# Kernel tuning notes

Measured on AMD Instinct MI355X. Metric: run time of the kernel, lower is better.

## Reference

```python
import math
import jax, jax.numpy as jnp
from jax import lax

D_MODEL = 2048
BATCH = 1
SEQ = 8192
DEPTH = 4

HEAD_DIM = 128
N_HEADS_A = 8
N_HEADS_B = 8
Q_BLOCK = 128
MOBA_BLOCK = 256
MOBA_TOPK = 3
MOBA_Q_CHUNK = 64
N_BUCKETS = 32
MAX_DISTANCE = 128
MLA_HEADS = 16
MLA_Q_RANK = 512
MLA_KV_RANK = 512
MLA_NOPE = 128
MLA_ROPE = 64
MLA_V = 128
ROPE_THETA = 10000.0
D_FF = -(-8 * D_MODEL // (3 * 256)) * 256
DEEPNORM_ALPHA = (2 * DEPTH) ** 0.25
DEEPNORM_BETA = (8 * DEPTH) ** -0.25
N_EVEN = (DEPTH + 1) // 2
N_ODD = DEPTH // 2

DA = N_HEADS_A * HEAD_DIM
DB = N_HEADS_B * HEAD_DIM
AB_SPLITS = (DA, 2 * DA, 3 * DA, 3 * DA + N_HEADS_A,
             3 * DA + N_HEADS_A + DB, 3 * DA + N_HEADS_A + 2 * DB)
AB_IN = 3 * DA + N_HEADS_A + 3 * DB
AB_OUT = DA + DB
MLA_IN = MLA_Q_RANK + MLA_KV_RANK + MLA_ROPE


def layer_norm(x, g, b, eps=1e-5):
    xf = x.astype(jnp.float32)
    mu = jnp.mean(xf, axis=-1, keepdims=True)
    var = jnp.mean(jnp.square(xf - mu), axis=-1, keepdims=True)
    return ((xf - mu) * lax.rsqrt(var + eps)).astype(x.dtype) * g + b


def rms_norm(x, g, eps=1e-6):
    xf = x.astype(jnp.float32)
    return (xf * lax.rsqrt(jnp.mean(jnp.square(xf), axis=-1, keepdims=True) + eps)).astype(x.dtype) * g


def t5_bucket(rel):
    n = jnp.maximum(rel, 0)
    max_exact = N_BUCKETS // 2
    nf = jnp.maximum(n, 1).astype(jnp.float32)
    large = max_exact + (jnp.log(nf / max_exact) / math.log(MAX_DISTANCE / max_exact)
                         * (N_BUCKETS - max_exact)).astype(jnp.int32)
    large = jnp.minimum(large, N_BUCKETS - 1)
    return jnp.where(n < max_exact, n, large)


def rope_tables(S, dtype):
    inv = ROPE_THETA ** (-jnp.arange(0, MLA_ROPE, 2, dtype=jnp.float32) / MLA_ROPE)
    ang = jnp.arange(S, dtype=jnp.float32)[:, None] * inv[None, :]
    return jnp.cos(ang).astype(dtype), jnp.sin(ang).astype(dtype)


def apply_rope(x, cos, sin):
    x1, x2 = jnp.split(x, 2, axis=-1)
    c = cos[None, :, None, :]
    s = sin[None, :, None, :]
    return jnp.concatenate([x1 * c - x2 * s, x1 * s + x2 * c], axis=-1)


def causal_attention(q, k, v, log_decay=None):
    B, S, H, Dq = q.shape
    Dv = v.shape[-1]
    scale = Dq ** -0.5
    kpos = jnp.arange(S)
    cT = None if log_decay is None else jnp.cumsum(log_decay, axis=1).transpose(0, 2, 1)

    def block(i):
        start = i * Q_BLOCK
        qb = lax.dynamic_slice_in_dim(q, start, Q_BLOCK, axis=1)
        qpos = start + jnp.arange(Q_BLOCK)
        s = jnp.einsum('bqhd,bkhd->bhqk', qb, k, preferred_element_type=jnp.float32) * scale
        if cT is not None:
            cq = lax.dynamic_slice_in_dim(cT, start, Q_BLOCK, axis=2)
            s = s + (cq[..., :, None] - cT[..., None, :])
        s = jnp.where(qpos[:, None] >= kpos[None, :], s, -jnp.inf)
        p = jax.nn.softmax(s, axis=-1).astype(v.dtype)
        return jnp.einsum('bhqk,bkhd->bqhd', p, v)

    out = lax.map(block, jnp.arange(S // Q_BLOCK))
    return out.transpose(1, 0, 2, 3, 4).reshape(B, S, H, Dv)


def moba_attention(q, k, v, rel_bias):
    B, S, H, D = q.shape
    nb = -(-S // MOBA_BLOCK)
    pad = nb * MOBA_BLOCK - S
    kp = jnp.pad(k, ((0, 0), (0, pad), (0, 0), (0, 0)))
    vp = jnp.pad(v, ((0, 0), (0, pad), (0, 0), (0, 0)))
    kbt = kp.reshape(B, nb, MOBA_BLOCK, H, D).transpose(0, 3, 1, 2, 4)
    vbt = vp.reshape(B, nb, MOBA_BLOCK, H, D).transpose(0, 3, 1, 2, 4)
    k_mean = jnp.mean(kbt.astype(jnp.float32), axis=3)
    topk = min(MOBA_TOPK, nb)
    scale = D ** -0.5
    offs = jnp.arange(MOBA_BLOCK)
    bias_t = rel_bias.T.astype(jnp.float32)
    bi = jnp.arange(B)[:, None, None, None]
    hi = jnp.arange(H)[None, :, None, None]
    hi5 = jnp.arange(H)[None, :, None, None, None]

    def chunk(i):
        start = i * MOBA_Q_CHUNK
        qc = lax.dynamic_slice_in_dim(q, start, MOBA_Q_CHUNK, axis=1)
        qpos = start + jnp.arange(MOBA_Q_CHUNK)
        own = start // MOBA_BLOCK
        g = jnp.einsum('bqhd,bhnd->bhqn', qc.astype(jnp.float32), k_mean)
        g = jnp.where(jnp.arange(nb) < own, g, -jnp.inf)
        _, sel = lax.top_k(g, topk)
        valid = sel < own
        k_sel = kbt[bi, hi, sel]
        v_sel = vbt[bi, hi, sel]
        s_sel = jnp.einsum('bqhd,bhqnkd->bhqnk', qc, k_sel,
                           preferred_element_type=jnp.float32) * scale
        kpos_sel = sel[..., None] * MOBA_BLOCK + offs
        rel_sel = qpos[None, None, :, None, None] - kpos_sel
        s_sel = s_sel + bias_t[hi5, t5_bucket(rel_sel)]
        s_sel = jnp.where(valid[..., None], s_sel, -jnp.inf)
        k_own = lax.dynamic_slice_in_dim(kp, own * MOBA_BLOCK, MOBA_BLOCK, axis=1)
        v_own = lax.dynamic_slice_in_dim(vp, own * MOBA_BLOCK, MOBA_BLOCK, axis=1)
        rel_own = qpos[:, None] - (own * MOBA_BLOCK + offs)[None, :]
        s_own = jnp.einsum('bqhd,bkhd->bhqk', qc, k_own,
                           preferred_element_type=jnp.float32) * scale
        s_own = s_own + bias_t[:, t5_bucket(rel_own)][None]
        s_own = jnp.where(rel_own >= 0, s_own, -jnp.inf)
        s_all = jnp.concatenate(
            [s_sel.reshape(B, H, MOBA_Q_CHUNK, topk * MOBA_BLOCK), s_own], axis=-1)
        p = jax.nn.softmax(s_all, axis=-1).astype(v.dtype)
        p_sel = p[..., :topk * MOBA_BLOCK].reshape(B, H, MOBA_Q_CHUNK, topk, MOBA_BLOCK)
        p_own = p[..., topk * MOBA_BLOCK:]
        return (jnp.einsum('bhqnk,bhqnkd->bqhd', p_sel, v_sel)
                + jnp.einsum('bhqk,bkhd->bqhd', p_own, v_own))

    out = lax.map(chunk, jnp.arange(S // MOBA_Q_CHUNK))
    return out.transpose(1, 0, 2, 3, 4).reshape(B, S, H, D)


def fox_moba_mixer(x, w_in, b_f, w_out, rel_bias):
    B, S, _ = x.shape
    h = x @ w_in
    qa, ka, va, fa, qb, kb, vb = jnp.split(h, AB_SPLITS, axis=-1)
    shp_a = (B, S, N_HEADS_A, HEAD_DIM)
    shp_b = (B, S, N_HEADS_B, HEAD_DIM)
    log_f = jax.nn.log_sigmoid((fa + b_f).astype(jnp.float32))
    ya = causal_attention(qa.reshape(shp_a), ka.reshape(shp_a), va.reshape(shp_a), log_f)
    yb = moba_attention(qb.reshape(shp_b), kb.reshape(shp_b), vb.reshape(shp_b), rel_bias)
    y = jnp.concatenate([ya.reshape(B, S, DA), yb.reshape(B, S, DB)], axis=-1)
    return y @ w_out


def mla_mixer(x, w_in, q_norm_g, kv_norm_g, w_uq, w_ukv, w_out, cos, sin):
    B, S, _ = x.shape
    h = x @ w_in
    cq, ckv, k_rope = jnp.split(h, (MLA_Q_RANK, MLA_Q_RANK + MLA_KV_RANK), axis=-1)
    cq = rms_norm(cq, q_norm_g)
    ckv = rms_norm(ckv, kv_norm_g)
    q = (cq @ w_uq).reshape(B, S, MLA_HEADS, MLA_NOPE + MLA_ROPE)
    kv = (ckv @ w_ukv).reshape(B, S, MLA_HEADS, MLA_NOPE + MLA_V)
    q_nope, q_rope = jnp.split(q, (MLA_NOPE,), axis=-1)
    k_nope, v = jnp.split(kv, (MLA_NOPE,), axis=-1)
    q_rope = apply_rope(q_rope, cos, sin)
    k_rope = apply_rope(k_rope[:, :, None, :], cos, sin)
    q = jnp.concatenate([q_nope, q_rope], axis=-1)
    k = jnp.concatenate(
        [k_nope, jnp.broadcast_to(k_rope, (B, S, MLA_HEADS, MLA_ROPE))], axis=-1)
    y = causal_attention(q, k, v)
    return y.reshape(B, S, MLA_HEADS * MLA_V) @ w_out


def swiglu(x, w_gate, w_up, w_down):
    return (jax.nn.silu(x @ w_gate) * (x @ w_up)) @ w_down


def setup_inputs(seed: int = 0) -> dict:
    key = jax.random.key(seed)
    ks = jax.random.split(key, 16)
    f32 = jnp.float32

    def w(k, shape, fan_in, gain=1.0):
        return jax.random.normal(k, shape, f32) * (gain * fan_in ** -0.5)

    x = jax.random.normal(ks[0], (BATCH, SEQ, D_MODEL), f32)
    ab_w_in = w(ks[1], (N_EVEN, D_MODEL, AB_IN), D_MODEL)
    ab_forget_bias = 3.0 + 0.1 * jax.random.normal(ks[2], (N_EVEN, N_HEADS_A), f32)
    ab_w_out = w(ks[3], (N_EVEN, AB_OUT, D_MODEL), AB_OUT, DEEPNORM_BETA)
    rel_bias = 0.2 * jax.random.normal(ks[4], (N_BUCKETS, N_HEADS_B), f32)
    mla_w_in = w(ks[5], (N_ODD, D_MODEL, MLA_IN), D_MODEL)
    mla_q_norm = 1.0 + 0.02 * jax.random.normal(ks[6], (N_ODD, MLA_Q_RANK), f32)
    mla_kv_norm = 1.0 + 0.02 * jax.random.normal(ks[7], (N_ODD, MLA_KV_RANK), f32)
    mla_w_uq = w(ks[8], (N_ODD, MLA_Q_RANK, MLA_HEADS * (MLA_NOPE + MLA_ROPE)), MLA_Q_RANK)
    mla_w_ukv = w(ks[9], (N_ODD, MLA_KV_RANK, MLA_HEADS * (MLA_NOPE + MLA_V)), MLA_KV_RANK)
    mla_w_out = w(ks[10], (N_ODD, MLA_HEADS * MLA_V, D_MODEL), MLA_HEADS * MLA_V, DEEPNORM_BETA)
    ffn_w_gate = w(ks[11], (DEPTH, D_MODEL, D_FF), D_MODEL)
    ffn_w_up = w(ks[12], (DEPTH, D_MODEL, D_FF), D_MODEL)
    ffn_w_down = w(ks[13], (DEPTH, D_FF, D_MODEL), D_FF, DEEPNORM_BETA)
    ln_g = 1.0 + 0.02 * jax.random.normal(ks[14], (DEPTH, 2, D_MODEL), f32)
    ln_b = 0.02 * jax.random.normal(ks[15], (DEPTH, 2, D_MODEL), f32)
    return {"x": x, "ab_w_in": ab_w_in, "ab_forget_bias": ab_forget_bias,
            "ab_w_out": ab_w_out, "rel_bias": rel_bias, "mla_w_in": mla_w_in,
            "mla_q_norm": mla_q_norm, "mla_kv_norm": mla_kv_norm, "mla_w_uq": mla_w_uq,
            "mla_w_ukv": mla_w_ukv, "mla_w_out": mla_w_out, "ffn_w_gate": ffn_w_gate,
            "ffn_w_up": ffn_w_up, "ffn_w_down": ffn_w_down, "ln_g": ln_g, "ln_b": ln_b}


def reference(x, ab_w_in, ab_forget_bias, ab_w_out, rel_bias, mla_w_in, mla_q_norm,
              mla_kv_norm, mla_w_uq, mla_w_ukv, mla_w_out, ffn_w_gate, ffn_w_up,
              ffn_w_down, ln_g, ln_b):
    S = x.shape[1]
    cos, sin = rope_tables(S, x.dtype)
    for layer in range(DEPTH):
        j = layer // 2
        if layer % 2 == 0:
            y = fox_moba_mixer(x, ab_w_in[j], ab_forget_bias[j], ab_w_out[j], rel_bias)
        else:
            y = mla_mixer(x, mla_w_in[j], mla_q_norm[j], mla_kv_norm[j], mla_w_uq[j],
                          mla_w_ukv[j], mla_w_out[j], cos, sin)
        x = layer_norm(DEEPNORM_ALPHA * x + y, ln_g[layer, 0], ln_b[layer, 0])
        y = swiglu(x, ffn_w_gate[layer], ffn_w_up[layer], ffn_w_down[layer])
        x = layer_norm(DEEPNORM_ALPHA * x + y, ln_g[layer, 1], ln_b[layer, 1])
    return x
```

## Files before the change

### kernel.hip

```cpp
#include <hip/hip_runtime.h>
#include <hip/hip_cooperative_groups.h>
#include <hip/hip_bf16.h>
#include <cstdio>
#include <cstdint>
#include <cmath>
namespace pg8 {
__device__ __forceinline__ int tid_opq() { int t = threadIdx.x; asm volatile("" : "+v"(t)); return t; }
#define PG8_LAS __attribute__((address_space(3)))
typedef unsigned short bf16_t;
typedef short bf16x8 __attribute__((ext_vector_type(8)));
typedef float f32x4 __attribute__((ext_vector_type(4)));
typedef unsigned u32x4 __attribute__((ext_vector_type(4)));
constexpr int BM = 256, BK = 64, HALF = 128, HTB = HALF * BK * 2  , STAGE_BYTES = 8 * HTB, NXCD = 8, WGM = 8;

__host__ __device__ __forceinline__ int lds_byte(int r, int c) { const int st = (r >> 4) * 2 + (c >> 5), rr = r & 15, cc = c & 31, ob = rr * 64 + cc * 2; return st * 1024 + (ob ^ (((ob >> 9) & 1) << 5)); }
__host__ __device__ __forceinline__ void stage_rc(int b, int& R, int& C) { const int st = b / 1024, sb = b % 1024, swz = sb ^ (((sb >> 9) & 1) << 5); R = (st >> 1) * 16 + swz / 64; C = (st & 1) * 32 + (swz % 64) / 2; }
__host__ __device__ __forceinline__ int perm32(int rho) { const int n = rho >> 4, i = rho & 15; return 8 * (i >> 2) + 4 * n + (i & 3); }

struct Unit { int pm, pn; };
struct Gemm { const bf16_t* A; const bf16_t* Bt; int M, N, K; };

struct StaticOrder {
    int nM, nN, nwg, G, c;
    __host__ __device__ void init(int M, int N, int G_, int c_) { nM = M / BM; nN = N / BM; nwg = nM * nN; G = G_; c = c_; }
// ... 380 lines not shown
        for (int j = 0; j < 4; ++j) { const f32x4 a = *(const f32x4*)(ck + 8 * j), b = *(const f32x4*)(ck + 32 + 8 * j);
#pragma unroll
            for (int i = 0; i < 4; ++i) { p0[4 * j + i] += cqs - a[i]; p1[4 * j + i] += cqs - b[i]; } }
    } else if constexpr (MODE == 1) {
        const bool sel = (selbits >> (kb >> 8)) & 1u;
        if (qlo - (kb + 63) >= 128) {
            const float bb = C.b31;
#pragma unroll
            for (int r = 0; r < 16; ++r) { p0[r] += bb; p1[r] += bb; }
        } else {
            const int dq = qlo + r32 - kb - 4 * hi;
#pragma unroll
            for (int r = 0; r < 16; ++r) { const int c = (r & 3) + 8 * (r >> 2);
                int r0 = dq - c, r1 = dq - c - 32; r0 = r0 < 0 ? 0 : (r0 > 128 ? 128 : r0); r1 = r1 < 0 ? 0 : (r1 > 128 ? 128 : r1);
                p0[r] += C.tab[r0]; p1[r] += C.tab[r1]; }
        }
        if (!sel) { const float NEG = -__builtin_inff();
#pragma unroll
            for (int r = 0; r < 16; ++r) { p0[r] = NEG; p1[r] = NEG; } }
    }
}
#define ROW(p, k0, rr) ((p) + (size_t)((k0) + (rr)) * D + sc)
#define VMW() asm volatile("s_waitcnt vmcnt(0)" ::: "memory")
#define VMWN(n) asm volatile("s_waitcnt vmcnt(%0)" :: "i"(n) : "memory")
#define RLOAD(k0) do { if constexpr (MODE == 2) S.st_r = *reinterpret_cast<const bf16x8*>(C.K2 + (size_t)((k0) + (tid >> 3)) * 64 + (tid & 7) * 8); } while (0)
#define SLOAD_H(Kp, Vp, k0) do { S.st_v0 = load8<bf16>(ROW(Vp, k0, sr)); S.st_v1 = load8<bf16>(ROW(Vp, k0, 32 + sr));              \
                         S.st_k0 = load8<bf16>(ROW(Kp, k0, sr)); S.st_k1 = load8<bf16>(ROW(Kp, k0, 32 + sr)); RLOAD(k0); } while (0)
#define SWRITE_HK(bf) do { *(bf16x8*)(K_lds + (bf) * SHM_K + kws) = S.st_k0; *(bf16x8*)(K_lds + (bf) * SHM_K + kws + 32 * 256) = S.st_k1; \
                           if constexpr (MODE == 2) *(bf16x8*)(R_lds + (bf) * SHM_R + rws) = S.st_r; } while (0)
#define SWRITE_HV(bf) do { *(bf16x8*)(V_lds + (bf) * SHM_V + vst0) = S.st_v0; *(bf16x8*)(V_lds + (bf) * SHM_V + vst1) = S.st_v1; } while (0)
#define SWRITE_H(bf) do { SWRITE_HV(bf); SWRITE_HK(bf); } while (0)
template <int MODE>
__device__ __forceinline__ void att_prime(const Ref& cur, const Ctx& C, char* lds, Seam& S) {
    const int tid = pg8::tid_opq(), wid = __builtin_amdgcn_readfirstlane(tid >> 6), lane = tid & 63, r32 = lane & 31, hi = lane >> 5;
    const int sr = tid >> 4, sc = (tid & 15) * 8, kws = KSWZ(sr, sc * 2), rws = RSWZ(tid >> 3, tid & 7); char* K_lds = lds + 2 * SHM_V; char* R_lds = lds + LDS_R;
#pragma unroll
    for (int d0 = 0; d0 < 4; ++d0) S.qr[d0] = load8<bf16>(cur.Q + (size_t)(wid * QBLK + r32) * D + d0 * 16 + hi * 8);
    SLOAD_H(cur.K, cur.V, 0); VMW(); SWRITE_HK(0);
    __syncthreads();
}
template <int MODE>
__device__ __forceinline__ void att_block(const Ref& cur, const Ref& nxt, const Ctx& C, char* lds, Seam& S) {
    constexpr int MLA = (MODE == 2) ? 1 : 0;
    constexpr bool SK = false;
    constexpr int W = 0x7fffffff;
    const int tid = pg8::tid_opq(), wid = __builtin_amdgcn_readfirstlane(tid >> 6), lane = tid & 63, r32 = lane & 31, hi = lane >> 5;
    const int NT = cur.P0 / KVBLK + 4;
    const int qlo = cur.P0 + wid * QBLK, qm = qlo + r32 - 4 * hi;
    char* V_lds = lds; char* K_lds = lds + 2 * SHM_V; char* R_lds = lds + LDS_R;
    float* ws = (float*)(lds + 2 * SHM_V + 2 * SHM_K) + wid * 64; float* li_l = ws, * al_l = ws + 32;
    float m_reg = -1e30f, l_reg = 0; f32x16 o[4] = {};
    const int sr = tid >> 4, sc = (tid & 15) * 8, vst0 = v_st(sr, sc), vst1 = v_st(32 + sr, sc), kws = KSWZ(sr, sc * 2), rws = RSWZ(tid >> 3, tid & 7);
    const int vb0 = (int)(uintptr_t)V_lds + v_rd_base(lane);
    const bf16* Kh = cur.K; const bf16* Vh = cur.V;
    float cqs = 0.f; unsigned selbits = 0u;
    if constexpr (MODE == 0) cqs = C.cks[qlo + r32];
    if constexpr (MODE == 1) selbits = cur.selb[wid * QBLK + r32];
#define RESC(a) do { if (__any((a) < 1.f)) { if (hi == 0) al_l[r32] = (a); asm volatile("s_waitcnt lgkmcnt(0)" ::: "memory");              \
                     for (int d_ = 0; d_ < 4; ++d_) for (int r = 0; r < 16; ++r) o[d_][r] *= al_l[crow(r, hi)]; } } while (0)
#define KBASE(t) ((t) * KVBLK)
#define MASKT(P0_, P1_, t) do { const int kb_ = KBASE(t); bias_tile<MODE>(P0_, P1_, C, kb_, qlo, r32, hi, cqs, selbits); if (kb_ + KVBLK - 1 > qlo) mask_tile(P0_, P1_, qm - kb_, (unsigned)W); } while (0)
#define QKT(KB, PX0, PX1) do { qkt_mix<KB>(PX0, PX1, K_lds, r32, hi, S.qr, qhl); if constexpr (MODE == 2) qkt_rope<KB>(PX0, PX1, R_lds, r32, hi, q2l); } while (0)
    constexpr int NQL = 4;
#define SEAM_K0() do { VMWN(NQL); SWRITE_HK(0); SBAR(); } while (0)
    f32x16 pA0, pA1, pB0, pB1; float mnA, mnB, alA, alB; bf16x8 pa0, pa1, pa2, pa3;
    char* q2l = lds + LDS_X + wid * 4096 + lane * 16;
    char* qhl = lds + LDS_QH + wid * 4096 + lane * 16;
#pragma unroll
    for (int d0 = 4; d0 < 8; ++d0) *(bf16x8*)(qhl + (d0 - 4) * 1024) = load8<bf16>(cur.Q + (size_t)(wid * QBLK + r32) * D + d0 * 16 + hi * 8);
    if constexpr (MODE == 2) {
#pragma unroll
        for (int d0 = 0; d0 < 4; ++d0) *(bf16x8*)(q2l + d0 * 1024) = load8<bf16>(cur.Q2 + (size_t)(wid * QBLK + r32) * 64 + d0 * 16 + hi * 8); }
    SWRITE_HV(0); SBAR();
    if (NT > 1) { SLOAD_H(Kh, Vh, KBASE(1)); }
    SBAR(); QKT(0, pA0, pA1);
    MASKT(pA0, pA1, 0); partialSM<MLA>(pA0, pA1, m_reg, mnA, alA);
    if (NT > 1) { VMW(); SWRITE_H(1); }
    __syncthreads();
#define HALF_STEP(PX0, PX1, mnX, alX, PY0, PY1, alY, t, KB, VB, SB) do {                                                      \
        SBAR(); QKT(KB, PX0, PX1);                                                                                            \
        finishSM(PY0, PY1, alY, l_reg, pa0, pa1, pa2, pa3); SBAR();                                                           \
        if ((t) + 1 < NT) { SLOAD_H(Kh, Vh, KBASE((t) + 1)); SBAR(); }                                                        \
        pv_tile<VB, SK>(o, vb0, pa0, pa1, pa2, pa3, true); MASKT(PX0, PX1, (t)); partialSM<MLA>(PX0, PX1, m_reg, mnX, alX);   \
        __syncthreads();                                                                                                      \
        if ((t) + 1 < NT) { VMW(); SWRITE_H(SB); }                                                                            \
        RESC(alX); __syncthreads(); } while (0)
    for (int t = 1; t + 1 < NT; t += 2) {
        HALF_STEP(pB0, pB1, mnB, alB, pA0, pA1, alA, t, 1, 0, 0);
        HALF_STEP(pA0, pA1, mnA, alA, pB0, pB1, alB, t + 1, 0, 1, 1);
    }
    const bool even = (NT & 1) == 0;
    if (even) { SBAR(); QKT(1, pB0, pB1); SBAR(); }
    { SLOAD_H(nxt.K, nxt.V, 0); SBAR();
#pragma unroll
      for (int d0 = 0; d0 < 4; ++d0) S.qr[d0] = load8<bf16>(nxt.Q + (size_t)(wid * QBLK + r32) * D + d0 * 16 + hi * 8);
    }
    SBAR();
    finishSM(pA0, pA1, alA, l_reg, pa0, pa1, pa2, pa3); SBAR();
    pv_tile<0, SK>(o, vb0, pa0, pa1, pa2, pa3, true);
    if (even) { MASKT(pB0, pB1, NT - 1); partialSM<MLA>(pB0, pB1, m_reg, mnB, alB); __syncthreads(); RESC(alB);
        finishSM(pB0, pB1, alB, l_reg, pa0, pa1, pa2, pa3); SBAR(); pv_tile<1, SK>(o, vb0, pa0, pa1, pa2, pa3, true); }
    SBAR(); SEAM_K0();
    if (hi == 0) li_l[r32] = l_reg; asm volatile("s_waitcnt lgkmcnt(0)" ::: "memory");
    float rli[16];
#pragma unroll
    for (int r = 0; r < 16; ++r) rli[r] = __builtin_amdgcn_rcpf(li_l[crow(r, hi)]);
    bf16* Ow = cur.O + (size_t)(wid * QBLK) * OST;
#pragma unroll
    for (int r = 0; r < 16; ++r) { const int orow = crow(r, hi);
#pragma unroll
        for (int d0 = 0; d0 < 4; ++d0) { const float v = o[d0][r] * rli[r];
            const float vn = __shfl_xor(v, 1);
            if ((r32 & 1) == 0) *(unsigned*)(Ow + (size_t)orow * OST + d0 * 32 + r32) = cvtpk(v, vn); } }
    __syncthreads();
#undef RESC
#undef KBASE
#undef MASKT
#undef QKT
#undef SEAM_K0
#undef HALF_STEP
}
#undef ROW
#undef VMW
#undef VMWN
#undef RLOAD
#undef SLOAD_H
#undef SWRITE_HK
#undef SWRITE_HV
#undef SWRITE_H
#undef SBAR
#undef KSWZ
}
namespace cg = cooperative_groups;
#define LAS __attribute__((address_space(3)))
typedef unsigned short bf16r;
typedef unsigned v4u __attribute__((ext_vector_type(4)));
typedef float f32x4 __attribute__((ext_vector_type(4)));
constexpr int S_ = 8192, DM = 2048, DFF = 5632, NGU = 11264, ABIN = 6152, MLAIN = 1088, MLAINP = 1280;
constexpr float ALPHA = 1.681792830507429f;
constexpr float LN_EPS = 1e-5f, RMS_EPS = 1e-6f;
constexpr int LDS_BYTES = 155648;
constexpr size_t MiB = 1u << 20;
constexpr size_t E_WIN_E = (size_t)6144 * 2048, E_W2K = (size_t)2048 * 2048, E_WIN_O = (size_t)MLAINP * 2048, E_WUQ = (size_t)3072 * 512, E_WUKV = (size_t)4096 * 512,
                 E_WGU = (size_t)NGU * 2048, E_WDN = (size_t)2048 * DFF;
constexpr size_t O_WIN_E = 0, O_WOUT_E = O_WIN_E + 2 * E_WIN_E, O_WIN_O = O_WOUT_E + 2 * E_W2K, O_WUQ = O_WIN_O + 2 * E_WIN_O, O_WUKV = O_WUQ + 2 * E_WUQ,
                 O_WOUT_O = O_WUKV + 2 * E_WUKV, O_WGU = O_WOUT_O + 2 * E_W2K, O_WDN = O_WGU + 4 * E_WGU, O_WEND = O_WDN + 4 * E_WDN;
constexpr size_t WS_W = 0;
constexpr size_t WS_XF = ((O_WEND * 2 + MiB - 1) / MiB) * MiB;
constexpr size_t WS_XB = WS_XF + 64 * MiB;
constexpr size_t WS_Z = WS_XB + 32 * MiB;
constexpr size_t WS_AO = WS_Z + 64 * MiB;
constexpr size_t WS_ACT = WS_AO + 32 * MiB;
constexpr size_t WS_SMALL = WS_ACT + 160 * MiB;
constexpr size_t WS_COS = WS_SMALL, WS_SIN = WS_COS + 1 * MiB, WS_LOGF = WS_SIN + 1 * MiB, WS_KPART = WS_LOGF + 1 * MiB, WS_END = WS_KPART + 1 * MiB;
constexpr size_t A_HM = 0, A_CQN = 20 * MiB, A_CKVN = 28 * MiB, A_KR = 36 * MiB, A_QN = 40 * MiB, A_QR = 72 * MiB, A_KN = 88 * MiB, A_V = 120 * MiB;

struct Args { const float* in[16]; float* out; unsigned char* ws; int ph_lo, ph_hi; };

__device__ __forceinline__ unsigned f2bf(float f) { unsigned u = __builtin_bit_cast(unsigned, f); return (u + 0x7fffu + ((u >> 16) & 1u)) >> 16; }
__device__ __forceinline__ unsigned pk2(float lo, float hi) { return f2bf(lo) | (f2bf(hi) << 16); }
__device__ __forceinline__ float bf2f(unsigned short b) { return __builtin_bit_cast(float, (unsigned)b << 16); }
__device__ __forceinline__ float wave_sum(float v) {
#pragma unroll
    for (int o = 1; o < 64; o <<= 1) v += __shfl_xor(v, o);
    return v;
}
#define LDS_WAIT() asm volatile("s_waitcnt lgkmcnt(0)" ::: "memory")

__device__ __forceinline__ int map_row(int mode, int n) {
    switch (mode) {
        case 1: return n < 3072 ? n : (n < 3080 ? -1 : n - 8);
        case 2: { const int h = n / 192, d = n % 192; if (d < 128) return h * 128 + d; const int r = d - 128; return 2048 + (h >> 2) * 256 + (r >> 5) * 128 + (h & 3) * 32 + (r & 31); }
        case 3: return (n >> 7) * 256 + (n & 127);
        case 4: return (n >> 7) * 256 + 128 + (n & 127);
        default: return n;
    }
}
__device__ __forceinline__ void transpose_item(const float* W, int K, int N, bf16r* WT, int mode, LAS float* scr, int item, int lane) {
    const int nblk = (N + 31) >> 5, kb = item / nblk, nb = item - kb * nblk, k0 = 64 * kb, n0 = 32 * nb;
    const int nn = n0 + (lane & 31); const bool okn = nn < N;
#pragma unroll 8
    for (int i = 0; i < 32; ++i) { const int kk = 2 * i + (lane >> 5); scr[kk * 33 + (lane & 31)] = okn ? W[(size_t)(k0 + kk) * N + nn] : 0.f; }
    LDS_WAIT(); asm volatile("" ::: "memory");
    const int c = lane & 7;
#pragma unroll
    for (int j = 0; j < 4; ++j) { const int n = (lane >> 3) + 8 * j; const LAS float* s = scr + (8 * c) * 33 + n;
        v4u o; o.x = pk2(s[0 * 33], s[1 * 33]); o.y = pk2(s[2 * 33], s[3 * 33]); o.z = pk2(s[4 * 33], s[5 * 33]); o.w = pk2(s[6 * 33], s[7 * 33]);
        const int gn = n0 + n; const int dr = gn < N ? map_row(mode, gn) : -1;
        if (dr >= 0) *(v4u*)(WT + (size_t)dr * K + k0 + 8 * c) = o; }
    LDS_WAIT(); asm volatile("" ::: "memory");
}
struct WDesc { int in_idx; unsigned src_off; int K, N, mode; unsigned dst_off; int nitems; };
#define WD(ii, so, K_, N_, md, dof) { ii, (unsigned)(so), K_, N_, md, (unsigned)(dof), ((K_) / 64) * (((N_) + 31) / 32) }
__constant__ WDesc g_wdesc[24] = {
    WD(1, 0, 2048, ABIN, 1, O_WIN_E), WD(1, (size_t)2048 * ABIN, 2048, ABIN, 1, O_WIN_E + E_WIN_E),
    WD(3, 0, 2048, 2048, 0, O_WOUT_E), WD(3, E_W2K, 2048, 2048, 0, O_WOUT_E + E_W2K),
    WD(5, 0, 2048, MLAIN, 0, O_WIN_O), WD(5, (size_t)2048 * MLAIN, 2048, MLAIN, 0, O_WIN_O + E_WIN_O),
    WD(8, 0, 512, 3072, 2, O_WUQ), WD(8, E_WUQ, 512, 3072, 2, O_WUQ + E_WUQ),
    WD(9, 0, 512, 4096, 0, O_WUKV), WD(9, E_WUKV, 512, 4096, 0, O_WUKV + E_WUKV),
    WD(10, 0, 2048, 2048, 0, O_WOUT_O), WD(10, E_W2K, 2048, 2048, 0, O_WOUT_O + E_W2K),
    WD(11, 0, 2048, DFF, 3, O_WGU), WD(11, (size_t)2048 * DFF, 2048, DFF, 3, O_WGU + E_WGU), WD(11, (size_t)2 * 2048 * DFF, 2048, DFF, 3, O_WGU + 2 * E_WGU), WD(11, (size_t)3 * 2048 * DFF, 2048, DFF, 3, O_WGU + 3 * E_WGU),
    WD(12, 0, 2048, DFF, 4, O_WGU), WD(12, (size_t)2048 * DFF, 2048, DFF, 4, O_WGU + E_WGU), WD(12, (size_t)2 * 2048 * DFF, 2048, DFF, 4, O_WGU + 2 * E_WGU), WD(12, (size_t)3 * 2048 * DFF, 2048, DFF, 4, O_WGU + 3 * E_WGU),
    WD(13, 0, DFF, 2048, 0, O_WDN), WD(13, E_WDN, DFF, 2048, 0, O_WDN + E_WDN), WD(13, 2 * E_WDN, DFF, 2048, 0, O_WDN + 2 * E_WDN), WD(13, 3 * E_WDN, DFF, 2048, 0, O_WDN + 3 * E_WDN)
};
#undef WD

__device__ __forceinline__ void load_wfT(LAS float* wfT, const float* Win  ) {
    for (int idx = pg8::tid_opq(); idx < 16384; idx += 512) { const int k = idx >> 3, h = idx & 7; wfT[h * 2048 + k] = Win[(size_t)k * ABIN + 3072 + h]; }
    __syncthreads();
}
__device__ __forceinline__ void row_phase(int gw, int NGW, int lane, const float* src, bool do_ln, const float* g, const float* b, float* dst_f, bf16r* dst_b,
                                          const LAS float* wfT, const float* fbias, float* logf) {
    for (int m = gw; m < S_; m += NGW) {
        const f32x4* xr = (const f32x4*)(src + (size_t)m * DM) + lane;
        f32x4 v[8];
#pragma unroll
        for (int j = 0; j < 8; ++j) v[j] = xr[64 * j];
        if (do_ln) {
            float s = 0.f;
#pragma unroll
            for (int j = 0; j < 8; ++j) s += (v[j].x + v[j].y) + (v[j].z + v[j].w);
            const float mean = wave_sum(s) * (1.f / DM); float s2 = 0.f;
#pragma unroll
            for (int j = 0; j < 8; ++j) { v[j] = v[j] - mean; s2 += (v[j].x * v[j].x + v[j].y * v[j].y) + (v[j].z * v[j].z + v[j].w * v[j].w); }
            const float rstd = 1.f / sqrtf(wave_sum(s2) * (1.f / DM) + LN_EPS);
#pragma unroll
            for (int j = 0; j < 8; ++j) { const f32x4 gg = *((const f32x4*)g + lane + 64 * j), bb = *((const f32x4*)b + lane + 64 * j); v[j] = v[j] * rstd * gg + bb; }
        }
        if (dst_f) { f32x4* o = (f32x4*)(dst_f + (size_t)m * DM) + lane;
#pragma unroll
            for (int j = 0; j < 8; ++j) o[64 * j] = v[j]; }
        if (dst_b) { unsigned long long* o8 = (unsigned long long*)(dst_b + (size_t)m * DM) + lane;
#pragma unroll
            for (int j = 0; j < 8; ++j) o8[64 * j] = (unsigned long long)pk2(v[j].x, v[j].y) | ((unsigned long long)pk2(v[j].z, v[j].w) << 32); }
        if (logf) {
            float mine = 0.f;
#pragma unroll 1
            for (int h = 0; h < 8; ++h) { float a = 0.f;
#pragma unroll
                for (int j = 0; j < 8; ++j) { const f32x4 w = *((const LAS f32x4*)(wfT + h * 2048) + lane + 64 * j); a += (v[j].x * w.x + v[j].y * w.y) + (v[j].z * w.z + v[j].w * w.w); }
                a = wave_sum(a); if (lane == h) mine = a; }
            if (lane < 8) { const float zf = mine + fbias[lane];
                logf[(size_t)lane * S_ + m] = fminf(zf, 0.f) - log1pf(__expf(-fabsf(zf))); }
        }
    }
}
__device__ __forceinline__ void mla_row_phase(int gw, int NGW, int lane, const bf16r* HM, const float* gq, const float* gkv, const float* cosT, const float* sinT,
                                              bf16r* CQN, bf16r* CKVN, bf16r* KR) {
    float gqv[8], gkvv[8];
#pragma unroll
    for (int e = 0; e < 8; ++e) { gqv[e] = gq[8 * lane + e]; gkvv[e] = gkv[8 * lane + e]; }
    for (int m = gw; m < S_; m += NGW) {
        const bf16r* row = HM + (size_t)m * MLAINP;
        const v4u a = *((const v4u*)row + lane), c = *((const v4u*)(row + 512) + lane);
        float xa[8], xc[8];
#pragma unroll
        for (int e = 0; e < 4; ++e) { xa[2 * e] = __builtin_bit_cast(float, a[e] << 16); xa[2 * e + 1] = __builtin_bit_cast(float, a[e] & 0xffff0000u);
                                      xc[2 * e] = __builtin_bit_cast(float, c[e] << 16); xc[2 * e + 1] = __builtin_bit_cast(float, c[e] & 0xffff0000u); }
        float sa = 0.f, sc2 = 0.f;
#pragma unroll
        for (int e = 0; e < 8; ++e) { sa += xa[e] * xa[e]; sc2 += xc[e] * xc[e]; }
        const float ra = 1.f / sqrtf(wave_sum(sa) * (1.f / 512.f) + RMS_EPS), rc = 1.f / sqrtf(wave_sum(sc2) * (1.f / 512.f) + RMS_EPS);
        v4u oa, oc;
#pragma unroll
        for (int e = 0; e < 4; ++e) { oa[e] = pk2(xa[2 * e] * ra * gqv[2 * e], xa[2 * e + 1] * ra * gqv[2 * e + 1]); oc[e] = pk2(xc[2 * e] * rc * gkvv[2 * e], xc[2 * e + 1] * rc * gkvv[2 * e + 1]); }
        *((v4u*)(CQN + (size_t)m * 512) + lane) = oa; *((v4u*)(CKVN + (size_t)m * 512) + lane) = oc;
        if (lane < 32) { const float x1 = bf2f(row[1024 + lane]), x2 = bf2f(row[1056 + lane]), cc = cosT[(size_t)m * 32 + lane], ss = sinT[(size_t)m * 32 + lane];
            KR[(size_t)m * 64 + lane] = (bf16r)f2bf(x1 * cc - x2 * ss); KR[(size_t)m * 64 + 32 + lane] = (bf16r)f2bf(x1 * ss + x2 * cc); }
    }
}
__device__ __forceinline__ void sincos_d(double r, float& s, float& c) {
    const double x = r * r;
    double ps = 6.446950284384474e-26;
    ps = ps * x - 3.8681701706306835e-23; ps = ps * x + 1.9572941063391263e-20; ps = ps * x - 8.22063524662433e-18; ps = ps * x + 2.8114572543455206e-15;
    ps = ps * x - 7.647163731819816e-13; ps = ps * x + 1.6059043836821613e-10; ps = ps * x - 2.505210838544172e-8; ps = ps * x + 2.7557319223985893e-6;
    ps = ps * x - 1.984126984126984e-4; ps = ps * x + 8.333333333333333e-3; ps = ps * x - 0.16666666666666666; ps = ps * x + 1.0;
    double pc = 1.6117375710961184e-24;
    pc = pc * x - 8.896791392450574e-22; pc = pc * x + 4.110317623312165e-19; pc = pc * x - 1.5619206968586225e-16; pc = pc * x + 4.779477332387385e-14;
    pc = pc * x - 1.1470745597729725e-11; pc = pc * x + 2.08767569878681e-9; pc = pc * x - 2.755731922398589e-7; pc = pc * x + 2.48015873015873e-5;
    pc = pc * x - 1.3888888888888889e-3; pc = pc * x + 4.1666666666666664e-2; pc = pc * x - 0.5; pc = pc * x + 1.0;
    s = (float)(r * ps); c = (float)pc;
}

__device__ __forceinline__ void fox_scan(const float* logf_h, float* cks, float* wsum  ) {
    const int tid = pg8::tid_opq(), lane = tid & 63, wid = tid >> 6;
    float v[16];
#pragma unroll
    for (int q = 0; q < 4; ++q) { const f32x4 t = *(const f32x4*)(logf_h + tid * 16 + q * 4); v[4 * q] = t.x; v[4 * q + 1] = t.y; v[4 * q + 2] = t.z; v[4 * q + 3] = t.w; }
#pragma unroll
    for (int i = 1; i < 16; ++i) v[i] += v[i - 1];
    const float tot = v[15]; float sc = tot;
#pragma unroll
    for (int o = 1; o < 64; o <<= 1) { const float n = __shfl_up(sc, o); if (lane >= o) sc += n; }
    if (lane == 63) wsum[wid] = sc;
    __syncthreads();
    float pre = 0.f;
    for (int w = 0; w < wid; ++w) pre += wsum[w];
    const float excl = pre + sc - tot;
#pragma unroll
    for (int i = 0; i < 16; ++i) cks[tid * 16 + i] = (excl + v[i]) * 11.313708498984761f;
    __syncthreads();
}
__device__ __forceinline__ void moba_gate(const bf16r* Qh  , const float* kpart_h  , const float* rel_bias, int h, int qb0, int qb1,
                                          float* kmean  , float* tab  , unsigned* selb  ) {
    const int tid = pg8::tid_opq();
    for (int i = tid; i < 32 * 128; i += 512) { const int n = i >> 7, d = i & 127; kmean[i] = (kpart_h[(n * 2) * 128 + d] + kpart_h[(n * 2 + 1) * 128 + d]) * (1.f / 256.f); }
    if (tid <= 128) { int bkt; if (tid < 16) bkt = tid; else { bkt = 16 + (int)(log2f((float)tid * (1.f / 16.f)) * (16.f / 3.f)); bkt = bkt > 31 ? 31 : bkt; }
        tab[tid] = rel_bias[bkt * 8 + h] * 11.313708498984761f; }
    __syncthreads();
#pragma unroll 1
    for (int pass = 0; pass < 2; ++pass) {
        const int own = pass ? qb1 : qb0;
        if (tid < 256) {
            const bf16r* qrow = Qh + (size_t)(own * 256 + tid) * 128;
            v4u qv[16];
#pragma unroll
            for (int c = 0; c < 16; ++c) qv[c] = *((const v4u*)qrow + c);
            float v0 = -__builtin_inff(), v1 = v0, v2 = v0; int i0 = -1, i1 = -1, i2 = -1;
#pragma unroll 1
            for (int n = 0; n < own; ++n) {
                const float* km = kmean + n * 128; float g0 = 0.f, g1 = 0.f;
#pragma unroll
                for (int c = 0; c < 16; ++c) { const f32x4 k0 = *(const f32x4*)(km + c * 8), k1 = *(const f32x4*)(km + c * 8 + 4); const v4u q = qv[c];
                    g0 += __builtin_bit_cast(float, q.x << 16) * k0.x + __builtin_bit_cast(float, q.x & 0xffff0000u) * k0.y + __builtin_bit_cast(float, q.y << 16) * k0.z + __builtin_bit_cast(float, q.y & 0xffff0000u) * k0.w;
                    g1 += __builtin_bit_cast(float, q.z << 16) * k1.x + __builtin_bit_cast(float, q.z & 0xffff0000u) * k1.y + __builtin_bit_cast(float, q.w << 16) * k1.z + __builtin_bit_cast(float, q.w & 0xffff0000u) * k1.w; }
                const float g = g0 + g1;
                if (g > v0) { v2 = v1; i2 = i1; v1 = v0; i1 = i0; v0 = g; i0 = n; }
                else if (g > v1) { v2 = v1; i2 = i1; v1 = g; i1 = n; }
                else if (g > v2) { v2 = g; i2 = n; }
            }
            unsigned bits = 1u << own;
            if (i0 >= 0) bits |= 1u << i0; if (i1 >= 0) bits |= 1u << i1; if (i2 >= 0) bits |= 1u << i2;
            selb[pass * 256 + tid] = bits;
        }
    }
    __syncthreads();
}

__global__ void __launch_bounds__(512, 2) mega_fwd(Args args) {
    extern __shared__ __attribute__((aligned(16))) unsigned char lds[];
    cg::grid_group grid = cg::this_grid();
#define ARGIN(k) (args.in[k])
#define PHASE_ENV() \
    int G = gridDim.x, bx = blockIdx.x; asm volatile("" : "+s"(G), "+s"(bx)); const int tid = pg8::tid_opq(), lane = tid & 63, wave = __builtin_amdgcn_readfirstlane(tid >> 6); (void)lane; \
    const int vcu = (G % 8 == 0) ? (bx % 8) * (G / 8) + bx / 8 : bx; const int gw = vcu * 8 + wave, NGW = G * 8; \
    unsigned char* ws = args.ws; asm volatile("" : "+s"(ws)); \
    bf16r* WB = (bf16r*)(ws + WS_W); float* XF = (float*)(ws + WS_XF); bf16r* XB = (bf16r*)(ws + WS_XB); float* Z = (float*)(ws + WS_Z); bf16r* AO = (bf16r*)(ws + WS_AO); \
    unsigned char* ACT = ws + WS_ACT; float* COS = (float*)(ws + WS_COS); float* SIN = (float*)(ws + WS_SIN); float* LOGF = (float*)(ws + WS_LOGF); float* KPART = (float*)(ws + WS_KPART); \
    (void)WB; (void)XF; (void)XB; (void)Z; (void)AO; (void)ACT; (void)COS; (void)SIN; (void)LOGF; (void)KPART; (void)gw; (void)NGW; (void)vcu;
    LAS unsigned char* ldsl = (LAS unsigned char*)lds;
    const int lo = args.ph_lo, hi = args.ph_hi; int ph = 0;
#define PH_ON (ph >= lo && ph < hi)
#define PH_END do { if (ph >= lo && ph + 1 < hi) grid.sync(); ++ph; } while (0)

    if (PH_ON) {
        PHASE_ENV();
        LAS float* scr = (LAS float*)(ldsl + wave * 16384);
        int total = 0;
#pragma unroll 1
        for (int d = 0; d < 24; ++d) total += g_wdesc[d].nitems;
#pragma unroll 1
        for (int it = gw; it < total; it += NGW) {
            int r = it, d = 0;
#pragma unroll 1
            while (r >= g_wdesc[d].nitems) { r -= g_wdesc[d].nitems; ++d; }
            const WDesc wd = g_wdesc[d];
            transpose_item(args.in[wd.in_idx] + wd.src_off, wd.K, wd.N, WB + wd.dst_off, wd.mode, scr, r, lane);
        }
        { const int gt = vcu * 512 + tid, NT_ = G * 512; const v4u z4 = (v4u){0u, 0u, 0u, 0u};
          for (int i = gt; i < 2 * 192 * 2048 / 8; i += NT_) { const int j = i / (192 * 2048 / 8), r = i - j * (192 * 2048 / 8);
              *((v4u*)(WB + O_WIN_O + (size_t)j * E_WIN_O + (size_t)MLAIN * 2048) + r) = z4; }
          for (int i = gt; i < S_ * 32; i += NT_) { const int t = i >> 5, k = i & 31;
              const float inv = powf(10000.f, -(float)(2 * k) / 64.f); const float ang = (float)t * inv;
              const double a = (double)ang; const double kk = __builtin_rint(a * 0.15915494309189535); const double rr = __builtin_fma(-kk, 6.283185307179586, a);
              float s, c; sincos_d(rr, s, c); COS[i] = c; SIN[i] = s; } }
        __syncthreads();
        load_wfT((LAS float*)ldsl, ARGIN(1));
        row_phase(gw, NGW, lane, ARGIN(0), false, nullptr, nullptr, nullptr, XB, (const LAS float*)ldsl, ARGIN(2), LOGF);
        __syncthreads();
    }
    PH_END;

#pragma unroll 1
    for (int L = 0; L < 4; ++L) {
        const int odd = L & 1, j = L >> 1, nsteps = odd ? 9 : 7;
#pragma unroll 1
        for (int st = 0; st < nsteps; ++st) {
            int kind, u = -1;
            if (odd) { if (st < 4) kind = st + 1; else u = st - 4; } else { if (st == 0) kind = 0; else if (st == 1) kind = 4; else u = st - 2; }
            if (u >= 0) kind = (u == 0 || u == 3) ? 5 : (u == 2 ? 7 : 6);
            if (PH_ON) {
                PHASE_ENV();
                if (kind == 0) {
                    pg8::Gemm g{XB, WB + O_WIN_E + (size_t)j * E_WIN_E, S_, 6144, 2048}; pg8::StaticOrder So; So.init(S_, 6144, G, bx);
                    pg8::EpiHeads E{(bf16r*)ACT, 4, 8, 4, KPART};
                    pg8::gemm_phase<pg8::EpiHeads, pg8::StaticOrder, true, true>(ldsl, g, So, E);
                } else if (kind == 1) {
                    pg8::Gemm g{XB, WB + O_WIN_O + (size_t)j * E_WIN_O, S_, MLAINP, 2048}; pg8::StaticOrder So; So.init(S_, MLAINP, G, bx);
                    pg8::EpiPlain E{(bf16r*)(ACT + A_HM), MLAINP};
                    pg8::gemm_phase<pg8::EpiPlain, pg8::StaticOrder, true, true>(ldsl, g, So, E);
                } else if (kind == 2) {
                    mla_row_phase(gw, NGW, lane, (const bf16r*)(ACT + A_HM), ARGIN(6) + j * 512, ARGIN(7) + j * 512, COS, SIN,
                                  (bf16r*)(ACT + A_CQN), (bf16r*)(ACT + A_CKVN), (bf16r*)(ACT + A_KR));
                } else if (kind == 3) {
                    { pg8::Gemm g{(const bf16r*)(ACT + A_CQN), WB + O_WUQ + (size_t)j * E_WUQ, S_, 3072, 512}; pg8::StaticOrder So; So.init(S_, 3072, G, bx);
                      pg8::EpiQup E{(bf16r*)(ACT + A_QN), (bf16r*)(ACT + A_QR), COS, SIN};
                      pg8::gemm_phase<pg8::EpiQup, pg8::StaticOrder, true, true>(ldsl, g, So, E); }
                    { pg8::Gemm g{(const bf16r*)(ACT + A_CKVN), WB + O_WUKV + (size_t)j * E_WUKV, S_, 4096, 512}; pg8::StaticOrder So; So.init(S_, 4096, G, bx);
                      pg8::EpiKVup E{(bf16r*)(ACT + A_KN), (bf16r*)(ACT + A_V)};
                      pg8::gemm_phase<pg8::EpiKVup, pg8::StaticOrder, true, true>(ldsl, g, So, E); }
                } else if (kind == 4) {
                    using namespace att;
                    char* al = (char*)lds;
#pragma unroll 1
                    for (int item = vcu; item < 256; item += G) {
                        const int h16 = item >> 4, pr = item & 15, qb0 = pr, qb1 = 31 - pr;
                        const size_t HS = (size_t)S_ * 128;
                        Seam Sm;
                        if (odd) {
                            const bf16* QN = (const bf16*)(ACT + A_QN) + h16 * HS; const bf16* QR = (const bf16*)(ACT + A_QR) + (size_t)h16 * S_ * 64;
                            const bf16* KN = (const bf16*)(ACT + A_KN) + h16 * HS; const bf16* VV = (const bf16*)(ACT + A_V) + h16 * HS;
                            bf16* Oh = (bf16*)AO + h16 * 128;
                            Ctx C{(const bf16*)(ACT + A_KR), nullptr, nullptr, 0.f};
                            Ref r0{QN + (size_t)qb0 * 256 * 128, KN, VV, QR + (size_t)qb0 * 256 * 64, Oh + (size_t)qb0 * 256 * OST, qb0 * 256, nullptr};
                            Ref r1{QN + (size_t)qb1 * 256 * 128, KN, VV, QR + (size_t)qb1 * 256 * 64, Oh + (size_t)qb1 * 256 * OST, qb1 * 256, nullptr};
                            att_prime<2>(r0, C, al, Sm); att_block<2>(r0, r1, C, al, Sm); att_block<2>(r1, r1, C, al, Sm);
                        } else if (h16 < 8) {
                            const bf16* Qh = (const bf16*)ACT + (size_t)(0 * 8 + h16) * HS; const bf16* Kh = (const bf16*)ACT + (size_t)(1 * 8 + h16) * HS; const bf16* Vh = (const bf16*)ACT + (size_t)(2 * 8 + h16) * HS;
                            bf16* Oh = (bf16*)AO + h16 * 128;
                            float* cks = (float*)(al + LDS_X);
                            fox_scan(LOGF + (size_t)h16 * S_, cks, (float*)(al + 2 * SHM_V + 2 * SHM_K));
                            Ctx C{nullptr, cks, nullptr, 0.f};
                            Ref r0{Qh + (size_t)qb0 * 256 * 128, Kh, Vh, nullptr, Oh + (size_t)qb0 * 256 * OST, qb0 * 256, nullptr};
                            Ref r1{Qh + (size_t)qb1 * 256 * 128, Kh, Vh, nullptr, Oh + (size_t)qb1 * 256 * OST, qb1 * 256, nullptr};
                            att_prime<0>(r0, C, al, Sm); att_block<0>(r0, r1, C, al, Sm); att_block<0>(r1, r1, C, al, Sm);
                        } else {
                            const int h = h16 - 8;
                            const bf16* Qh = (const bf16*)ACT + (size_t)(3 * 8 + h) * HS; const bf16* Kh = (const bf16*)ACT + (size_t)(4 * 8 + h) * HS; const bf16* Vh = (const bf16*)ACT + (size_t)(5 * 8 + h) * HS;
                            bf16* Oh = (bf16*)AO + h16 * 128;
                            float* kmean = (float*)(al + LDS_X); float* tab = (float*)(al + LDS_TAB); unsigned* selb = (unsigned*)(al + LDS_SEL);
                            moba_gate((const bf16r*)Qh, KPART + (size_t)h * 32 * 2 * 128, ARGIN(4), h, qb0, qb1, kmean, tab, selb);
                            Ctx C{nullptr, nullptr, tab, tab[128]};
                            Ref r0{Qh + (size_t)qb0 * 256 * 128, Kh, Vh, nullptr, Oh + (size_t)qb0 * 256 * OST, qb0 * 256, selb};
                            Ref r1{Qh + (size_t)qb1 * 256 * 128, Kh, Vh, nullptr, Oh + (size_t)qb1 * 256 * OST, qb1 * 256, selb + 256};
                            att_prime<1>(r0, C, al, Sm); att_block<1>(r0, r1, C, al, Sm); att_block<1>(r1, r1, C, al, Sm);
                        }
                        asm volatile("s_waitcnt vmcnt(0)" ::: "memory"); __syncthreads();
                    }
                } else if (kind == 5) {
                    const bool isdown = (u == 3);
                    const bf16r* A = isdown ? (const bf16r*)ACT : AO;
                    const bf16r* Bw = isdown ? WB + O_WDN + (size_t)L * E_WDN : (odd ? WB + O_WOUT_O + (size_t)j * E_W2K : WB + O_WOUT_E + (size_t)j * E_W2K);
                    const float* xres = (!isdown && L == 0) ? ARGIN(0) : XF;
                    pg8::Gemm g{A, Bw, S_, 2048, isdown ? DFF : 2048}; pg8::StaticOrder So; So.init(S_, 2048, G, bx);
                    pg8::EpiResid E{xres, Z, ALPHA};
                    pg8::gemm_phase<pg8::EpiResid, pg8::StaticOrder, true, true>(ldsl, g, So, E);
                } else if (kind == 6) {
                    const int which = (u == 4) ? 1 : 0;
                    const float* gp = ARGIN(14) + (size_t)(L * 2 + which) * DM; const float* bp = ARGIN(15) + (size_t)(L * 2 + which) * DM;
                    const bool last = (L == 3 && which == 1);
                    const bool fg = (which == 1 && L == 1);
                    if (fg) load_wfT((LAS float*)ldsl, ARGIN(1) + (size_t)1 * 2048 * ABIN);
                    row_phase(gw, NGW, lane, Z, true, gp, bp, last ? args.out : XF, last ? nullptr : XB, (const LAS float*)ldsl, ARGIN(2) + 8, fg ? LOGF : nullptr);
                    __syncthreads();
                } else {
                    pg8::Gemm g{XB, WB + O_WGU + (size_t)L * E_WGU, S_, NGU, 2048}; pg8::StaticOrder So; So.init(S_, NGU, G, bx);
                    pg8::EpiSwiglu E{(bf16r*)ACT, DFF};
                    pg8::gemm_phase<pg8::EpiSwiglu, pg8::StaticOrder, true, true>(ldsl, g, So, E);
                }
            }
            PH_END;
        }
    }
#undef PH_ON
#undef PH_END
}

extern "C" void kernel_launch(void* const* d_in, const int* in_sizes, int n_in, void* d_out, int out_size, void* d_ws, size_t ws_size, hipStream_t stream) {
    static int grid = 0;
    if (grid == 0) {
        if (n_in != 16 || out_size != S_ * DM || ws_size < WS_END) { fprintf(stderr, "kernel_launch: unexpected shapes (n_in %d out %d ws %zu need %zu)\n", n_in, out_size, ws_size, (size_t)WS_END); grid = -1; return; }
        int dev = 0, cus = 0, per_cu = 0;
        (void)hipGetDevice(&dev); (void)hipDeviceGetAttribute(&cus, hipDeviceAttributeMultiprocessorCount, dev);
        if (hipFuncSetAttribute((const void*)mega_fwd, hipFuncAttributeMaxDynamicSharedMemorySize, LDS_BYTES) != hipSuccess) fprintf(stderr, "kernel_launch: hipFuncSetAttribute failed\n");
        if (hipOccupancyMaxActiveBlocksPerMultiprocessor(&per_cu, (const void*)mega_fwd, 512, LDS_BYTES) != hipSuccess || per_cu < 1) { fprintf(stderr, "kernel_launch: occupancy query says %d\n", per_cu); per_cu = 1; }
        (void)hipGetLastError();
        if (cus <= 0) cus = 256;
        grid = cus;
    }
    if (grid < 0) return;
    Args a{};
    for (int i = 0; i < 16; ++i) a.in[i] = (const float*)d_in[i];
    a.out = (float*)d_out; a.ws = (unsigned char*)d_ws; a.ph_lo = 0; a.ph_hi = 1000;
    void* params[] = {&a};
    hipError_t e = hipLaunchCooperativeKernel((const void*)mega_fwd, dim3(grid), dim3(512), params, LDS_BYTES, stream);
    if (e != hipSuccess) fprintf(stderr, "kernel_launch: cooperative launch failed: %s (grid %d)\n", hipGetErrorString(e), grid);
}
```

Before: 6.164 ms.

## Replace cooperative grid syncs with hierarchical per-XCD atomic barrier

```diff
diff --git a/kernel.hip b/kernel.hip
--- a/kernel.hip
+++ b/kernel.hip
@@ -556,7 +556,7 @@
 constexpr size_t WS_AO = WS_Z + 64 * MiB;
 constexpr size_t WS_ACT = WS_AO + 32 * MiB;
 constexpr size_t WS_SMALL = WS_ACT + 160 * MiB;
-constexpr size_t WS_COS = WS_SMALL, WS_SIN = WS_COS + 1 * MiB, WS_LOGF = WS_SIN + 1 * MiB, WS_KPART = WS_LOGF + 1 * MiB, WS_END = WS_KPART + 1 * MiB;
+constexpr size_t WS_COS = WS_SMALL, WS_SIN = WS_COS + 1 * MiB, WS_LOGF = WS_SIN + 1 * MiB, WS_KPART = WS_LOGF + 1 * MiB, WS_BAR = WS_KPART + 512 * 1024, WS_END = WS_KPART + 1 * MiB;
 constexpr size_t A_HM = 0, A_CQN = 20 * MiB, A_CKVN = 28 * MiB, A_KR = 36 * MiB, A_QN = 40 * MiB, A_QR = 72 * MiB, A_KN = 88 * MiB, A_V = 120 * MiB;
 
 struct Args { const float* in[16]; float* out; unsigned char* ws; int ph_lo, ph_hi; };
@@ -741,6 +741,78 @@
     __syncthreads();
 }
 
+#define RLX_AGENT __ATOMIC_RELAXED, __HIP_MEMORY_SCOPE_AGENT
+#define XB_TMO      128
+#define XB_XCNT(j)  (256  + 64 * (j))
+#define XB_XSUB(j)  (1280 + 64 * (j))
+#define XB_XGEN(j)  (2304 + 64 * (j))
+#define XB_TOP      3328
+#define XB_TOPGEN   3392
+#define XCD_BAR_WORDS 3456
+#define XB_SPIN_CAP (1u << 18)
+
+__device__ __forceinline__ unsigned xb_ld(unsigned* p)              { return __hip_atomic_load(p, __ATOMIC_RELAXED, __HIP_MEMORY_SCOPE_AGENT); }
+__device__ __forceinline__ unsigned xb_add(unsigned* p, unsigned v) { return __hip_atomic_fetch_add(p, v, __ATOMIC_RELAXED, __HIP_MEMORY_SCOPE_AGENT); }
+__device__ __forceinline__ unsigned xb_xcc_id() { return (unsigned)__builtin_amdgcn_s_getreg((3 << 11) | 20) & 0xFu; }
+#define XB_SPIN(cond, bar) do { unsigned _sp = 0; while (cond) { __builtin_amdgcn_s_sleep(1); \
+    if ((++_sp & 255u) == 0u) { if (xb_ld(&(bar)[XB_TMO])) break; if (_sp > XB_SPIN_CAP) { atomicAdd(&(bar)[XB_TMO], 1u); break; } } } } while (0)
+
+struct XcdBarrier {
+    unsigned* bar; unsigned x;
+    volatile LAS unsigned* st;
+};
+
+__device__ __forceinline__ XcdBarrier xcd_barrier_post(unsigned* bar, volatile LAS unsigned* st) {
+    XcdBarrier b; b.bar = bar; b.x = xb_xcc_id(); b.st = st;
+    if (threadIdx.x == 0) (void)xb_add(&bar[XB_XCNT(b.x)], 1u);
+    return b;
+}
+__device__ __forceinline__ void xcd_barrier_complete(unsigned* bar, unsigned x, unsigned& nloc, unsigned& nx) {
+    const unsigned G = gridDim.x * gridDim.y * gridDim.z;
+    unsigned sum, cnt, mine, sp = 0u;
+    for (;;) {
+        sum = 0u; cnt = 0u; mine = 0u;
+#pragma unroll
+        for (unsigned j = 0; j < 16; ++j) { const unsigned c = xb_ld(&bar[XB_XCNT(j)]); sum += c; cnt += (c > 0u) ? 1u : 0u; mine = (j == x) ? c : mine; }
+        if (sum == G) break;
+        __builtin_amdgcn_s_sleep(1);
+        if ((++sp & 255u) == 0u) { if (xb_ld(&bar[XB_TMO])) break; if (sp > XB_SPIN_CAP) { atomicAdd(&bar[XB_TMO], 1u); break; } }
+    }
+    nloc = mine > 0u ? mine : 1u; nx = cnt > 0u ? cnt : 1u;
+}
+
+__device__ __forceinline__ void xcd_barrier(const XcdBarrier& b) {
+    asm volatile("s_waitcnt vmcnt(0)" ::: "memory");
+    __syncthreads();
+    if (threadIdx.x == 0) {
+        unsigned* bar = b.bar;
+        __builtin_amdgcn_s_waitcnt(0);
+        unsigned nloc = b.st[0], nx = b.st[1];
+        if (nloc == 0u) { xcd_barrier_complete(bar, b.x, nloc, nx); b.st[0] = nloc; b.st[1] = nx; }
+        const unsigned old = xb_add(&bar[XB_XSUB(b.x)], 1u);
+        const unsigned gen = old / nloc;
+        if (old + 1u == (gen + 1u) * nloc) {
+            __builtin_amdgcn_fence(__ATOMIC_RELEASE, "agent");
+            asm volatile("s_waitcnt vmcnt(0)" ::: "memory");
+            const unsigned og = xb_add(&bar[XB_TOP], 1u);
+            const unsigned tg = og / nx;
+            if (og + 1u == (tg + 1u) * nx) xb_add(&bar[XB_TOPGEN], 1u);
+            else XB_SPIN(xb_ld(&bar[XB_TOPGEN]) == tg, bar);
+            __builtin_amdgcn_fence(__ATOMIC_ACQUIRE, "agent");
+            xb_add(&bar[XB_XGEN(b.x)], 1u);
+            asm volatile("s_waitcnt vmcnt(0)" ::: "memory");
+        } else {
+            XB_SPIN(xb_ld(&bar[XB_XGEN(b.x)]) == gen, bar);
+            __builtin_amdgcn_fence(__ATOMIC_ACQUIRE, "agent");
+            asm volatile("s_waitcnt vmcnt(0)" ::: "memory");
+        }
+    }
+    __syncthreads();
+}
+
+#ifndef PROBE_DUP
+#define PROBE_DUP 0
+#endif
 __global__ void __launch_bounds__(512, 2) mega_fwd(Args args) {
     extern __shared__ __attribute__((aligned(16))) unsigned char lds[];
     cg::grid_group grid = cg::this_grid();
@@ -753,11 +825,18 @@
     unsigned char* ACT = ws + WS_ACT; float* COS = (float*)(ws + WS_COS); float* SIN = (float*)(ws + WS_SIN); float* LOGF = (float*)(ws + WS_LOGF); float* KPART = (float*)(ws + WS_KPART); \
     (void)WB; (void)XF; (void)XB; (void)Z; (void)AO; (void)ACT; (void)COS; (void)SIN; (void)LOGF; (void)KPART; (void)gw; (void)NGW; (void)vcu;
     LAS unsigned char* ldsl = (LAS unsigned char*)lds;
-    const int lo = args.ph_lo, hi = args.ph_hi; int ph = 0;
-#define PH_ON (ph >= lo && ph < hi)
-#define PH_END do { if (ph >= lo && ph + 1 < hi) grid.sync(); ++ph; } while (0)
+    int ph = 0; constexpr int nph = 1 + 7 + 9 + 7 + 9;
+    unsigned* barw = (unsigned*)(args.ws + WS_BAR);
+    if (blockIdx.x == 0) for (int i = threadIdx.x; i < XCD_BAR_WORDS; i += 512) barw[i] = 0u;
+    if (threadIdx.x < 16) ((LAS unsigned*)(ldsl + LDS_BYTES - 64))[threadIdx.x] = 0u;
+    __syncthreads();
+    XcdBarrier xbar; xbar.bar = barw; xbar.x = 0; xbar.st = nullptr;
+#define PH_ON (true)
+#define PH_END do { if (ph == 0) { grid.sync(); xbar = xcd_barrier_post(barw, (volatile LAS unsigned*)(ldsl + LDS_BYTES - 64)); } else if (ph + 1 < nph) { xcd_barrier(xbar); if (PROBE_DUP & 16) { xcd_barrier(xbar); xcd_barrier(xbar); } } ++ph; } while (0)
 
     if (PH_ON) {
+#pragma unroll 1
+      for (int rep = 0; rep < ((PROBE_DUP & 1) ? 2 : 1); ++rep) {
         PHASE_ENV();
         LAS float* scr = (LAS float*)(ldsl + wave * 16384);
         int total = 0;
@@ -782,6 +861,7 @@
         load_wfT((LAS float*)ldsl, ARGIN(1));
         row_phase(gw, NGW, lane, ARGIN(0), false, nullptr, nullptr, nullptr, XB, (const LAS float*)ldsl, ARGIN(2), LOGF);
         __syncthreads();
+      }
     }
     PH_END;
 
@@ -794,6 +874,9 @@
             if (odd) { if (st < 4) kind = st + 1; else u = st - 4; } else { if (st == 0) kind = 0; else if (st == 1) kind = 4; else u = st - 2; }
             if (u >= 0) kind = (u == 0 || u == 3) ? 5 : (u == 2 ? 7 : 6);
             if (PH_ON) {
+              const int dupmask = (kind == 4) ? 2 : ((kind == 6 || kind == 2) ? 4 : 8);
+#pragma unroll 1
+              for (int rep = 0; rep < ((PROBE_DUP & dupmask) ? 2 : 1); ++rep) {
                 PHASE_ENV();
                 if (kind == 0) {
                     pg8::Gemm g{XB, WB + O_WIN_E + (size_t)j * E_WIN_E, S_, 6144, 2048}; pg8::StaticOrder So; So.init(S_, 6144, G, bx);
@@ -872,6 +955,7 @@
                     pg8::EpiSwiglu E{(bf16r*)ACT, DFF};
                     pg8::gemm_phase<pg8::EpiSwiglu, pg8::StaticOrder, true, true>(ldsl, g, So, E);
                 }
+              }
             }
             PH_END;
         }
```

After: 5.623 ms. 1.1x faster.
